# Kernel tuning notes

Hardware: AMD Instinct MI355X
Metric: run time of the kernel (lower is better)

The kernel has to match this reference:

```python
"""One inference step (DEPTH=1 layer) of a hybrid decoder with parallel head groups (Hymba-style).

Each layer is one mixer sub-layer with sandwich RMSNorm and adaLN conditioning:
  shift, scale, gate = Linear(SiLU(c))
  h   = RMSNorm_pre(x) * (1 + scale) + shift
  P   = h @ w_in -> [u_a | v_a | z_a | x_b | z_b]   (single combined input projection)
  A: chunked gMLP spatial gating, 8 heads x 128 ch: y_a = u_a * (tril(W_s[h]) LN(v_a) + b_s[h]) * SiLU(z_a)
  B: S5 diagonal SSM, 64 channel groups x 16 ch, each group a 64-dim complex state (ZOH),
     y_b = GLU(Re(C h_t) + D*x_b) * SiLU(z_b)
  o   = concat(y_a, y_b) @ w_out
  out = x + gate * RMSNorm_post(o)

Inputs:
  x_prompt (BATCH, SEQ, D_MODEL), x_sample (DEC_BATCH, DEC_SEQ, D_MODEL)
  c_prompt (BATCH, D_MODEL),      c_sample (DEC_BATCH, D_MODEL)
  state_b_re, state_b_im (DEC_BATCH, N_GROUPS_B, P_STATE): S5 complex state after PAST_LEN tokens
  then the shared weights.
Output tuple:
  y_prompt            (BATCH, SEQ, D_MODEL)
  y_sample            (DEC_BATCH, DEC_SEQ, D_MODEL)
  state_a_v_sample    (DEC_BATCH, DEC_SEQ, D_A)          normalised v rows of the new chunk started at PAST_LEN
  state_b_re_prompt   (BATCH, N_GROUPS_B, P_STATE)
  state_b_im_prompt   (BATCH, N_GROUPS_B, P_STATE)
  state_b_re_sample   (DEC_BATCH, N_GROUPS_B, P_STATE)
  state_b_im_sample   (DEC_BATCH, N_GROUPS_B, P_STATE)
"""
import math
import jax, jax.numpy as jnp
from jax import lax

D_MODEL = 2048
BATCH = 4
SEQ = 2048
DEPTH = 1
DEC_BATCH = 128
DEC_SEQ = 1

D_MIX = D_MODEL
D_A = D_MIX // 2
D_B = D_MIX - D_A
CHUNK = 128
HEAD_A = 128
N_HEADS_A = D_A // HEAD_A
GROUP_B = 16
N_GROUPS_B = D_B // GROUP_B
P_STATE = 64
D_IN = 3 * D_A + 2 * D_B
EPS = 1e-6
DT_MIN = 1e-3
DT_MAX = 1e-1


def rmsnorm(x, g):
    xf = x.astype(jnp.float32)
    r = xf * lax.rsqrt(jnp.mean(xf * xf, axis=-1, keepdims=True) + EPS)
    return (r * g.astype(jnp.float32)).astype(x.dtype)


def layernorm(x, g, b):
    xf = x.astype(jnp.float32)
    mu = jnp.mean(xf, axis=-1, keepdims=True)
    xc = xf - mu
    r = xc * lax.rsqrt(jnp.mean(xc * xc, axis=-1, keepdims=True) + EPS)
    return (r * g.astype(jnp.float32) + b.astype(jnp.float32)).astype(x.dtype)


def adaln(c, w_c, b_c):
    m = jax.nn.silu(c) @ w_c + b_c
    return jnp.split(m, 3, axis=-1)


def chunk_mix(v, w_s, b_s):
    """v: (N, L, H, dh), positions start at a multiple of CHUNK. Causal within-chunk mixing."""
    n, L, H, dh = v.shape
    n_chunks = -(-L // CHUNK)
    pad = n_chunks * CHUNK - L
    vp = jnp.pad(v, ((0, 0), (0, pad), (0, 0), (0, 0)))
    vc = vp.reshape(n, n_chunks, CHUNK, H, dh)
    ws = jnp.tril(w_s)
    out = jnp.einsum('hts,bcshd->bcthd', ws, vc) + b_s.T[None, None, :, :, None]
    return out.reshape(n, n_chunks * CHUNK, H, dh)[:, :L]


def s5_discretize(a_re, a_im, log_dt, b_re, b_im):
    """Zero-order hold: Abar = exp(dt A), Bbar = (Abar - 1) / A * B (complex, split re/im)."""
    a_re = a_re.astype(jnp.float32)
    a_im = a_im.astype(jnp.float32)
    dt = jnp.exp(log_dt.astype(jnp.float32))[:, None]
    mag = jnp.exp(dt * a_re)
    abar_re = mag * jnp.cos(dt * a_im)
    abar_im = mag * jnp.sin(dt * a_im)
    num_re = abar_re - 1.0
    num_im = abar_im
    den = a_re * a_re + a_im * a_im
    coef_re = (num_re * a_re + num_im * a_im) / den
    coef_im = (num_im * a_re - num_re * a_im) / den
    b_re = b_re.astype(jnp.float32)
    b_im = b_im.astype(jnp.float32)
    bbar_re = coef_re[..., None] * b_re - coef_im[..., None] * b_im
    bbar_im = coef_re[..., None] * b_im + coef_im[..., None] * b_re
    return abar_re, abar_im, bbar_re, bbar_im


def _scan_combine(e1, e2):
    a1r, a1i, b1r, b1i = e1
    a2r, a2i, b2r, b2i = e2
    ar = a2r * a1r - a2i * a1i
    ai = a2r * a1i + a2i * a1r
    br = a2r * b1r - a2i * b1i + b2r
    bi = a2r * b1i + a2i * b1r + b2i
    return ar, ai, br, bi


def s5_branch(xb, h0_re, h0_im, a_re, a_im, log_dt, b_re, b_im, c_re, c_im, d_skip, w_glu, b_glu):
    """xb: (N, L, G, 16) float32; h0: (N, G, P). Returns GLU output (N, L, G, 16) and final state."""
    abar_re, abar_im, bbar_re, bbar_im = s5_discretize(a_re, a_im, log_dt, b_re, b_im)
    bu_re = jnp.einsum('nlgc,gpc->nlgp', xb, bbar_re)
    bu_im = jnp.einsum('nlgc,gpc->nlgp', xb, bbar_im)
    bu_re = bu_re.at[:, 0].add(abar_re * h0_re - abar_im * h0_im)
    bu_im = bu_im.at[:, 0].add(abar_re * h0_im + abar_im * h0_re)
    ar = jnp.broadcast_to(abar_re, bu_re.shape)
    ai = jnp.broadcast_to(abar_im, bu_re.shape)
    _, _, h_re, h_im = lax.associative_scan(_scan_combine, (ar, ai, bu_re, bu_im), axis=1)
    d = d_skip.astype(jnp.float32).reshape(N_GROUPS_B, GROUP_B)
    y = (jnp.einsum('nlgp,gcp->nlgc', h_re, c_re.astype(jnp.float32))
         - jnp.einsum('nlgp,gcp->nlgc', h_im, c_im.astype(jnp.float32))
         + d * xb)
    g = jnp.einsum('nlgc,gce->nlge', y, w_glu.astype(jnp.float32)) + b_glu.astype(jnp.float32)
    y = g[..., :GROUP_B] * jax.nn.sigmoid(g[..., GROUP_B:])
    return y, h_re[:, -1], h_im[:, -1]


def hybrid_layer(x, c, h0_re, h0_im, w_c, b_c, g_pre, w_in, ln_v_g, ln_v_b, w_s, b_s,
                 a_re, a_im, log_dt, b_re, b_im, c_re, c_im, d_skip, w_glu, b_glu, w_out, g_post):
    n, L, _ = x.shape
    shift, scale, gate = adaln(c, w_c, b_c)
    h = rmsnorm(x, g_pre) * (1.0 + scale[:, None, :]) + shift[:, None, :]
    proj = h @ w_in
    u_a, v_a, z_a, x_b, z_b = jnp.split(
        proj, [D_A, 2 * D_A, 3 * D_A, 3 * D_A + D_B], axis=-1)
    v_a = layernorm(v_a, ln_v_g, ln_v_b)
    mix = chunk_mix(v_a.reshape(n, L, N_HEADS_A, HEAD_A), w_s, b_s).reshape(n, L, D_A)
    y_a = u_a * mix * jax.nn.silu(z_a)
    xb = x_b.reshape(n, L, N_GROUPS_B, GROUP_B).astype(jnp.float32)
    y_b, h_re, h_im = s5_branch(xb, h0_re, h0_im, a_re, a_im, log_dt, b_re, b_im,
                                c_re, c_im, d_skip, w_glu, b_glu)
    y_b = y_b.reshape(n, L, D_B).astype(x.dtype) * jax.nn.silu(z_b)
    o = jnp.concatenate([y_a, y_b], axis=-1) @ w_out
    out = x + gate[:, None, :] * rmsnorm(o, g_post)
    return out, v_a, h_re, h_im


def setup_inputs(seed: int = 0) -> dict:
    key = jax.random.key(seed)
    ks = jax.random.split(key, 32)
    f32 = jnp.float32
    nrm = lambda k, s: jax.random.normal(k, s, f32)
    x_prompt = nrm(ks[0], (BATCH, SEQ, D_MODEL))
    x_sample = nrm(ks[1], (DEC_BATCH, DEC_SEQ, D_MODEL))
    c_prompt = nrm(ks[2], (BATCH, D_MODEL))
    c_sample = nrm(ks[3], (DEC_BATCH, D_MODEL))
    state_b_re = 0.3 * nrm(ks[4], (DEC_BATCH, N_GROUPS_B, P_STATE))
    state_b_im = 0.3 * nrm(ks[5], (DEC_BATCH, N_GROUPS_B, P_STATE))
    w_c = 0.2 * nrm(ks[6], (D_MODEL, 3 * D_MODEL)) * D_MODEL ** -0.5
    b_c = 0.02 * nrm(ks[7], (3 * D_MODEL,))
    g_pre = 1.0 + 0.05 * nrm(ks[8], (D_MODEL,))
    w_in = nrm(ks[9], (D_MODEL, D_IN)) * D_MODEL ** -0.5
    ln_v_g = 1.0 + 0.05 * nrm(ks[10], (D_A,))
    ln_v_b = 0.02 * nrm(ks[11], (D_A,))
    w_s = nrm(ks[12], (N_HEADS_A, CHUNK, CHUNK)) * CHUNK ** -0.5
    b_s = 1.0 + 0.1 * nrm(ks[13], (N_HEADS_A, CHUNK))
    a_re = -0.5 + 0.01 * nrm(ks[14], (N_GROUPS_B, P_STATE))
    a_im = math.pi * jnp.arange(P_STATE, dtype=f32)[None, :] + 0.01 * nrm(ks[15], (N_GROUPS_B, P_STATE))
    log_dt = jax.random.uniform(ks[16], (N_GROUPS_B,), f32, math.log(DT_MIN), math.log(DT_MAX))
    b_scale = (2.0 * GROUP_B) ** -0.5
    b_re = b_scale * nrm(ks[17], (N_GROUPS_B, P_STATE, GROUP_B))
    b_im = b_scale * nrm(ks[18], (N_GROUPS_B, P_STATE, GROUP_B))
    c_scale = (2.0 * P_STATE) ** -0.5
    c_re = c_scale * nrm(ks[19], (N_GROUPS_B, GROUP_B, P_STATE))
    c_im = c_scale * nrm(ks[20], (N_GROUPS_B, GROUP_B, P_STATE))
    d_skip = nrm(ks[21], (D_B,))
    w_glu = nrm(ks[22], (N_GROUPS_B, GROUP_B, 2 * GROUP_B)) * GROUP_B ** -0.5
    b_glu = 0.02 * nrm(ks[23], (N_GROUPS_B, 2 * GROUP_B))
    w_out = nrm(ks[24], (D_MIX, D_MODEL)) * D_MIX ** -0.5
    g_post = 1.0 + 0.05 * nrm(ks[25], (D_MODEL,))
    return {"x_prompt": x_prompt, "x_sample": x_sample, "c_prompt": c_prompt, "c_sample": c_sample,
            "state_b_re": state_b_re, "state_b_im": state_b_im,
            "w_c": w_c, "b_c": b_c, "g_pre": g_pre, "w_in": w_in, "ln_v_g": ln_v_g, "ln_v_b": ln_v_b,
            "w_s": w_s, "b_s": b_s, "a_re": a_re, "a_im": a_im, "log_dt": log_dt,
            "b_re": b_re, "b_im": b_im, "c_re": c_re, "c_im": c_im, "d_skip": d_skip,
            "w_glu": w_glu, "b_glu": b_glu, "w_out": w_out, "g_post": g_post}


def reference(x_prompt, x_sample, c_prompt, c_sample, state_b_re, state_b_im,
              w_c, b_c, g_pre, w_in, ln_v_g, ln_v_b, w_s, b_s, a_re, a_im, log_dt,
              b_re, b_im, c_re, c_im, d_skip, w_glu, b_glu, w_out, g_post):
    y_prompt = x_prompt
    y_sample = x_sample
    for layer in range(DEPTH):
        h0_re_p = jnp.zeros((x_prompt.shape[0], N_GROUPS_B, P_STATE), jnp.float32)
        h0_im_p = jnp.zeros((x_prompt.shape[0], N_GROUPS_B, P_STATE), jnp.float32)
        y_prompt, _, hp_re, hp_im = hybrid_layer(
            y_prompt, c_prompt, h0_re_p, h0_im_p, w_c, b_c, g_pre, w_in, ln_v_g, ln_v_b, w_s, b_s,
            a_re, a_im, log_dt, b_re, b_im, c_re, c_im, d_skip, w_glu, b_glu, w_out, g_post)
        y_sample, v_s, hs_re, hs_im = hybrid_layer(
            y_sample, c_sample, state_b_re.astype(jnp.float32), state_b_im.astype(jnp.float32),
            w_c, b_c, g_pre, w_in, ln_v_g, ln_v_b, w_s, b_s,
            a_re, a_im, log_dt, b_re, b_im, c_re, c_im, d_skip, w_glu, b_glu, w_out, g_post)
    return (y_prompt, y_sample, v_s, hp_re, hp_im, hs_re, hs_im)
```

## Files before the change

### kernel.hip

```cpp
#include <hip/hip_runtime.h>
#include <cstdio>
#include <cstdint>

#ifndef MK_N_LAUNCHES
#define MK_N_LAUNCHES 1
#endif

namespace pg8 {
#define PG8_LAS __attribute__((address_space(3)))
typedef unsigned short bf16_t;
typedef short bf16x8 __attribute__((ext_vector_type(8)));
typedef float f32x4 __attribute__((ext_vector_type(4)));
typedef unsigned u32x4 __attribute__((ext_vector_type(4)));
constexpr int BM = 256, BK = 64, HALF = 128, HTB = HALF * BK * 2  , STAGE_BYTES = 8 * HTB, NXCD = 8, WGM = 8;

__host__ __device__ __forceinline__ int lds_byte(int r, int c) { const int st = (r >> 4) * 2 + (c >> 5), rr = r & 15, cc = c & 31, ob = rr * 64 + cc * 2; return st * 1024 + (ob ^ (((ob >> 9) & 1) << 5)); }
__host__ __device__ __forceinline__ void stage_rc(int b, int& R, int& C) { const int st = b / 1024, sb = b % 1024, swz = sb ^ (((sb >> 9) & 1) << 5); R = (st >> 1) * 16 + swz / 64; C = (st & 1) * 32 + (swz % 64) / 2; }
__host__ __device__ __forceinline__ int perm32(int rho) { const int n = rho >> 4, i = rho & 15; return 8 * (i >> 2) + 4 * n + (i & 3); }

struct Unit { int pm, pn; };
struct Gemm { const bf16_t* A; const bf16_t* Bt; int M, N, K; };

struct StaticOrder {
    int nM, nN, nwg, G, c;
// ... 270 lines not shown
            asm volatile("s_waitcnt vmcnt(0)" ::: "memory");
        }
    }
    __syncthreads();
}

enum { I_XP = 0, I_XS, I_CP, I_CS, I_SRE, I_SIM, I_WC, I_BC, I_GPRE, I_WIN, I_LNG, I_LNB, I_WS, I_BS, I_ARE, I_AIM, I_LOGDT, I_BRE, I_BIM, I_CRE, I_CIM, I_DSKIP, I_WGLU, I_BGLU, I_WOUT, I_GPOST, N_IN };
struct Args { const float* in[N_IN]; float* out; unsigned char* ws; int ph_lo, ph_hi; };
struct Ctx { int tid, lane, wave, vcu, G; LAS unsigned char* lds; };

__device__ __forceinline__ float wave_sum(float v) {
#pragma unroll
    for (int o = 1; o < 64; o <<= 1) v += __shfl_xor(v, o);
    return v;
}

__device__ __forceinline__ double d_exp(double x) {
    const double k = __builtin_rint(x * 1.4426950408889634);
    const double r = (x - k * 0.6931471803691238) - k * 1.9082149292705877e-10;
    double p = 1.0 / 6227020800.0;
    p = p * r + 1.0 / 479001600.0; p = p * r + 1.0 / 39916800.0; p = p * r + 1.0 / 3628800.0; p = p * r + 1.0 / 362880.0; p = p * r + 1.0 / 40320.0;
    p = p * r + 1.0 / 5040.0; p = p * r + 1.0 / 720.0; p = p * r + 1.0 / 120.0; p = p * r + 1.0 / 24.0; p = p * r + 1.0 / 6.0; p = p * r + 0.5; p = p * r + 1.0; p = p * r + 1.0;
    const long long bits = ((long long)k + 1023ll) << 52;
    return p * __longlong_as_double(bits);
}
__device__ __forceinline__ void d_sincos(double th, double& s, double& c) {
    const double n = __builtin_rint(th * 0.63661977236758134);
    const double y = (th - n * 1.57079632673412561417) - n * 6.07710050650619224932e-11;
    const double z = y * y;
    double ps = -1.0 / 1307674368000.0; ps = ps * z + 1.0 / 6227020800.0; ps = ps * z - 1.0 / 39916800.0; ps = ps * z + 1.0 / 362880.0; ps = ps * z - 1.0 / 5040.0; ps = ps * z + 1.0 / 120.0; ps = ps * z - 1.0 / 6.0;
    const double sy = y + y * z * ps;
    double pc = 1.0 / 20922789888000.0; pc = pc * z - 1.0 / 87178291200.0; pc = pc * z + 1.0 / 479001600.0; pc = pc * z - 1.0 / 3628800.0; pc = pc * z + 1.0 / 40320.0; pc = pc * z - 1.0 / 720.0; pc = pc * z + 1.0 / 24.0; pc = pc * z - 0.5;
    const double cy = 1.0 + z * pc;
    const int q = (int)((long long)n & 3ll);
    s = (q == 0) ? sy : (q == 1) ? cy : (q == 2) ? -sy : -cy;
    c = (q == 0) ? cy : (q == 1) ? -sy : (q == 2) ? -cy : sy;
}

__device__ __forceinline__ void p0_transpose_item(const float* W, int K, int N, bf16* WT, LAS float* scr, int item, int lane) {
    const int nblk = N / 32, kb = item / nblk, nb = item % nblk, k0 = 64 * kb, n0 = 32 * nb;
#pragma unroll 8
    for (int i = 0; i < 32; ++i) { const int kk = 2 * i + (lane >> 5); scr[kk * 33 + (lane & 31)] = W[(size_t)(k0 + kk) * N + n0 + (lane & 31)]; }
    LDS_WAIT(); asm volatile("" ::: "memory");
    const int c = lane & 7;
#pragma unroll
    for (int j = 0; j < 4; ++j) { const int n = (lane >> 3) + 8 * j; const LAS float* s = scr + (8 * c) * 33 + n;
        v4u o; o.x = pk2(s[0 * 33], s[1 * 33]); o.y = pk2(s[2 * 33], s[3 * 33]); o.z = pk2(s[4 * 33], s[5 * 33]); o.w = pk2(s[6 * 33], s[7 * 33]);
        *(GAS v4u*)(WT + (size_t)(n0 + n) * K + k0 + 8 * c) = o; }
    LDS_WAIT(); asm volatile("" ::: "memory");
}
__device__ __forceinline__ void p0_prologue(const Args& a, const Ctx& C) {
    unsigned char* ws = a.ws;
    const int gt = C.vcu * 512 + C.tid, NT = C.G * 512;
    { unsigned* SC = (unsigned*)(ws + WS_SC); const float* cp = a.in[I_CP]; const float* cs = a.in[I_CS];
      for (int i = gt; i < 144 * 1024; i += NT) { const int m = i >> 10, k = (i & 1023) * 2; float c0 = 0.f, c1 = 0.f;
          if (m < NBATCH) { c0 = cp[m * DM + k]; c1 = cp[m * DM + k + 1]; } else if (m < NCOND) { c0 = cs[(m - NBATCH) * DM + k]; c1 = cs[(m - NBATCH) * DM + k + 1]; }
          const float s0 = c0 / (1.0f + expf(-c0)), s1 = c1 / (1.0f + expf(-c1));
          SC[i] = (m < NCOND) ? pk2(s0, s1) : 0u; } }
    { float* ABAR = (float*)(ws + WS_S5C + S5C_ABAR); float* A16 = (float*)(ws + WS_S5C + S5C_A16); float* A256 = (float*)(ws + WS_S5C + S5C_A256); bf16* BBAR = (bf16*)(ws + WS_S5C + S5C_BBAR);
      for (int i = gt; i < NG * PST; i += NT) { const int g = i >> 6, p = i & 63;
          const double are = (double)a.in[I_ARE][i], aim = (double)a.in[I_AIM][i], dt = d_exp((double)a.in[I_LOGDT][g]);
          double s, c; d_sincos(dt * aim, s, c); const double mag = d_exp(dt * are), abr = mag * c, abi = mag * s;
          ABAR[2 * i] = (float)abr; ABAR[2 * i + 1] = (float)abi;
          { double s2, c2; d_sincos(16.0 * dt * aim, s2, c2); const double m2 = d_exp(16.0 * dt * are); A16[2 * i] = (float)(m2 * c2); A16[2 * i + 1] = (float)(m2 * s2); }
          { double s2, c2; d_sincos(256.0 * dt * aim, s2, c2); const double m2 = d_exp(256.0 * dt * are); A256[2 * i] = (float)(m2 * c2); A256[2 * i + 1] = (float)(m2 * s2); }
          const double nr = abr - 1.0, ni = abi, den = are * are + aim * aim, cr = (nr * are + ni * aim) / den, ci = (ni * are - nr * aim) / den;
          const float* br = a.in[I_BRE] + (size_t)i * 16; const float* bi = a.in[I_BIM] + (size_t)i * 16;
          bf16* o_re = BBAR + (((size_t)g * 8 + 2 * (p >> 4)) * 16 + (p & 15)) * 16; bf16* o_im = o_re + 256;
#pragma unroll
          for (int ch = 0; ch < 16; ch += 2) { const double b0r = br[ch], b0i = bi[ch], b1r = br[ch + 1], b1i = bi[ch + 1];
              *(unsigned*)(o_re + ch) = pk2((float)(cr * b0r - ci * b0i), (float)(cr * b1r - ci * b1i));
              *(unsigned*)(o_im + ch) = pk2((float)(cr * b0i + ci * b0r), (float)(cr * b1i + ci * b1r)); } } }
    { LAS float* scr = (LAS float*)(C.lds + C.wave * 16384);
      const int gw = C.vcu * NWAVES + C.wave, NGW = C.G * NWAVES;
      constexpr int I_1 = (DM / 64) * (DIN / 32), I_2 = (DM / 64) * (DM / 32);
      for (int it = gw; it < I_1 + I_2; it += NGW) {
          if (it < I_1) p0_transpose_item(a.in[I_WIN], DM, DIN, (bf16*)(ws + WS_WIN), scr, it, C.lane);
          else p0_transpose_item(a.in[I_WOUT], DM, DM, (bf16*)(ws + WS_WOUT), scr, it - I_1, C.lane); } }
}

__device__ __forceinline__ void p1_adaln(const Args& a, const Ctx& C) {
    const float* wc = a.in[I_WC]; const float* bc = a.in[I_BC];
    const bf16* SC = (const bf16*)(a.ws + WS_SC); float* MOD = (float*)(a.ws + WS_MOD);
    LAS float* R = (LAS float*)C.lds;
    LAS bf16* T = (LAS bf16*)(C.lds + 18432 + C.wave * 2304);
    const int lane = C.lane, fr = lane & 15, fq = lane >> 4;
    for (int task = C.vcu; task < 192; task += C.G) {
        const int n0 = 32 * task, kb = 256 * C.wave;
        for (int i = C.tid; i < 144 * 32; i += 512) R[i] = 0.f;
        f32x4 acc[9][2];
#pragma unroll
        for (int mi = 0; mi < 9; ++mi) { acc[mi][0] = (f32x4){0.f, 0.f, 0.f, 0.f}; acc[mi][1] = (f32x4){0.f, 0.f, 0.f, 0.f}; }
        const float* wbase = wc + (size_t)(kb + (lane >> 3)) * 6144 + n0 + (lane & 7) * 4;
        const bf16* abase = SC + (size_t)fr * DM + kb + 8 * fq;
        f32x4 w0[4], w1[4], w2[4];
#pragma unroll
        for (int i = 0; i < 4; ++i) { w0[i] = *(const f32x4*)(wbase + (size_t)(8 * i) * 6144); w1[i] = *(const f32x4*)(wbase + (size_t)(32 + 8 * i) * 6144); }
        __syncthreads();
#pragma unroll 1
        for (int ks = 0; ks < 8; ++ks) {
            { const int kn = (ks + 2 < 8) ? ks + 2 : 7; const float* wp = wbase + (size_t)(32 * kn) * 6144;
#pragma unroll
              for (int i = 0; i < 4; ++i) w2[i] = *(const f32x4*)(wp + (size_t)(8 * i) * 6144); }
            bf16x8 af[9];
            { const bf16* ap = abase + 32 * ks;
#pragma unroll
              for (int mi = 0; mi < 9; ++mi) af[mi] = *(const bf16x8*)(ap + (size_t)(16 * mi) * DM); }
#pragma unroll
            for (int i = 0; i < 4; ++i) { const f32x4 v = w0[i]; v2u w; w.x = pk2(v[0], v[1]); w.y = pk2(v[2], v[3]);
                *(LAS v2u*)(T + ((lane >> 3) + 8 * i) * 36 + (lane & 7) * 4) = w; }
            LDS_WAIT();
            bf16x8 bfr[2];
#pragma unroll
            for (int ni = 0; ni < 2; ++ni)
#pragma unroll
                for (int e = 0; e < 8; ++e) bfr[ni][e] = (short)T[(8 * fq + e) * 36 + 16 * ni + fr];
            LDS_WAIT();
#pragma unroll
            for (int mi = 0; mi < 9; ++mi)
#pragma unroll
                for (int ni = 0; ni < 2; ++ni) acc[mi][ni] = __builtin_amdgcn_mfma_f32_16x16x32_bf16(af[mi], bfr[ni], acc[mi][ni], 0, 0, 0);
#pragma unroll
            for (int i = 0; i < 4; ++i) { w0[i] = w1[i]; w1[i] = w2[i]; }
        }
#pragma unroll
        for (int mi = 0; mi < 9; ++mi)
#pragma unroll
            for (int ni = 0; ni < 2; ++ni)
#pragma unroll
                for (int r = 0; r < 4; ++r) atomicAdd((float*)(R + (16 * mi + 4 * fq + r) * 32 + 16 * ni + fr), acc[mi][ni][r]);
        __syncthreads();
        for (int i = C.tid; i < NCOND * 32; i += 512) { const int m = i >> 5, n = i & 31; MOD[(size_t)m * 6144 + n0 + n] = R[i] + bc[n0 + n]; }
        __syncthreads();
    }
}

__device__ __forceinline__ void p2_prenorm(const Args& a, const Ctx& C) {
    const float* MOD = (const float*)(a.ws + WS_MOD); bf16* H = (bf16*)(a.ws + WS_H); const float* gp = a.in[I_GPRE];
    const int gw = C.vcu * NWAVES + C.wave, NGW = C.G * NWAVES, lane = C.lane;
    for (int r = gw; r < MP; r += NGW) {
        GAS v2u* o8 = (GAS v2u*)(H + (size_t)r * DM) + lane;
        if (r >= MTOK) {
#pragma unroll
            for (int j = 0; j < 8; ++j) o8[64 * j] = (v2u){0u, 0u};
            continue; }
        const float* xrow = (r < NBATCH * SEQ) ? a.in[I_XP] + (size_t)r * DM : a.in[I_XS] + (size_t)(r - NBATCH * SEQ) * DM;
        const int b = (r < NBATCH * SEQ) ? (r >> 11) : NBATCH + (r - NBATCH * SEQ);
        const float* shift = MOD + (size_t)b * 6144; const float* scale = shift + DM;
        f32x4 v[8]; float s = 0.f;
#pragma unroll
        for (int j = 0; j < 8; ++j) { v[j] = ((const f32x4*)xrow)[lane + 64 * j]; s += (v[j][0] * v[j][0] + v[j][1] * v[j][1]) + (v[j][2] * v[j][2] + v[j][3] * v[j][3]); }
        const float rinv = 1.0f / sqrtf(wave_sum(s) * (1.0f / DM) + EPS);
#pragma unroll
        for (int j = 0; j < 8; ++j) { const int c4 = lane + 64 * j; const f32x4 g = ((const f32x4*)gp)[c4], sc = ((const f32x4*)scale)[c4], sh = ((const f32x4*)shift)[c4];
            const f32x4 h = v[j] * rinv * g * (sc + 1.0f) + sh;
            o8[64 * j] = (v2u){pk2(h[0], h[1]), pk2(h[2], h[3])}; }
    }
}

__device__ __forceinline__ bf16x8 pack8(f32x4 lo, f32x4 hi) { v4u w; w.x = pk2(lo[0], lo[1]); w.y = pk2(lo[2], lo[3]); w.z = pk2(hi[0], hi[1]); w.w = pk2(hi[2], hi[3]); return __builtin_bit_cast(bf16x8, w); }
__device__ __forceinline__ bf16x8 pack4z(f32x4 lo) { v4u w; w.x = pk2(lo[0], lo[1]); w.y = pk2(lo[2], lo[3]); w.z = 0u; w.w = 0u; return __builtin_bit_cast(bf16x8, w); }
__device__ __forceinline__ bf16x8 raw4z(v2u x) { v4u w; w.x = x.x; w.y = x.y; w.z = 0u; w.w = 0u; return __builtin_bit_cast(bf16x8, w); }
#define MFMA16(A, B, Cc) __builtin_amdgcn_mfma_f32_16x16x32_bf16((A), (B), (Cc), 0, 0, 0)

struct S5C { f32x4 ar[4], ai[4]; bf16x8 Bf[8], Cf[4], Wv, Wg; f32x4 dsk, bv, bg; };
__device__ __forceinline__ void s5_load_consts(S5C& K, const Args& a, int g, int lane) {
    const int fr = lane & 15, q = lane >> 4;
    const float* ABAR = (const float*)(a.ws + WS_S5C + S5C_ABAR) + (size_t)g * 128;
    const bf16* BBAR = (const bf16*)(a.ws + WS_S5C + S5C_BBAR) + (size_t)g * 2048;
#pragma unroll
    for (int j = 0; j < 4; ++j) { const f32x4 x0 = *(const f32x4*)(ABAR + 2 * (16 * j + 4 * q)), x1 = *(const f32x4*)(ABAR + 2 * (16 * j + 4 * q) + 4);
        K.ar[j] = (f32x4){x0[0], x0[2], x1[0], x1[2]}; K.ai[j] = (f32x4){x0[1], x0[3], x1[1], x1[3]}; }
#pragma unroll
    for (int mt = 0; mt < 8; ++mt) K.Bf[mt] = raw4z(*(const v2u*)(BBAR + (mt * 16 + fr) * 16 + 4 * q));
    const float* cre = a.in[I_CRE] + ((size_t)g * 16 + fr) * 64; const float* cim = a.in[I_CIM] + ((size_t)g * 16 + fr) * 64;
#pragma unroll
    for (int j = 0; j < 4; ++j) { const f32x4 r4 = *(const f32x4*)(cre + 16 * j + 4 * q), i4 = *(const f32x4*)(cim + 16 * j + 4 * q); K.Cf[j] = pack8(r4, -i4); }
    const float* wg = a.in[I_WGLU] + (size_t)g * 512;
    { f32x4 v, gt;
#pragma unroll
      for (int e = 0; e < 4; ++e) { v[e] = wg[(4 * q + e) * 32 + fr]; gt[e] = wg[(4 * q + e) * 32 + 16 + fr]; }
      K.Wv = pack4z(v); K.Wg = pack4z(gt); }
    K.dsk = *(const f32x4*)(a.in[I_DSKIP] + g * 16 + 4 * q);
    K.bv = *(const f32x4*)(a.in[I_BGLU] + g * 32 + 4 * q); K.bg = *(const f32x4*)(a.in[I_BGLU] + g * 32 + 16 + 4 * q);
}
#define S5_UPDATE(K, hre, him, xq) do { const bf16x8 xb_ = raw4z(xq); \
    _Pragma("unroll") for (int j = 0; j < 4; ++j) { const f32x4 cre_ = K.ar[j] * hre[j] - K.ai[j] * him[j], cim_ = K.ar[j] * him[j] + K.ai[j] * hre[j]; \
        hre[j] = MFMA16(K.Bf[2 * j], xb_, cre_); him[j] = MFMA16(K.Bf[2 * j + 1], xb_, cim_); } } while (0)
__device__ __forceinline__ v2u s5_output(const S5C& K, const f32x4 (&hre)[4], const f32x4 (&him)[4], v2u xq, v2u zq) {
    f32x4 y = (f32x4){0.f, 0.f, 0.f, 0.f};
#pragma unroll
    for (int j = 0; j < 4; ++j) y = MFMA16(K.Cf[j], pack8(hre[j], him[j]), y);
    const f32x4 xf = (f32x4){bf_lo(xq.x), bf_hi(xq.x), bf_lo(xq.y), bf_hi(xq.y)};
    y = y + K.dsk * xf;
    const bf16x8 yb = pack4z(y);
    const f32x4 gv = MFMA16(K.Wv, yb, K.bv), gg = MFMA16(K.Wg, yb, K.bg);
    const f32x4 zf = (f32x4){bf_lo(zq.x), bf_hi(zq.x), bf_lo(zq.y), bf_hi(zq.y)};
    f32x4 o;
#pragma unroll
    for (int r = 0; r < 4; ++r) o[r] = gv[r] * __builtin_amdgcn_rcpf(1.0f + __expf(-gg[r])) * zf[r];
    return (v2u){pk2(o[0], o[1]), pk2(o[2], o[3])};
}

__device__ __forceinline__ void s5_prompt_task(const Args& a, const Ctx& C, int b, int g) {
    const bf16* PROJ = (const bf16*)(a.ws + WS_PROJ); bf16* Y = (bf16*)(a.ws + WS_Y);
    LAS unsigned char* XS = C.lds;
    LAS float* SH = (LAS float*)(C.lds + 65536);
    LAS float* TW = (LAS float*)(C.lds + 65536 + 128 * 132 * 4);
    const int lane = C.lane, n = lane & 15, q = lane >> 4, w = C.wave;
    const size_t row0 = (size_t)b * SEQ;
    __syncthreads();
    for (int i = C.tid; i < 4096; i += 512) { const int tok = i >> 1, hf = i & 1;
        *(LAS v4u*)(XS + tok * 32 + hf * 16) = *(const v4u*)(PROJ + (row0 + tok) * DIN + 3072 + g * 16 + hf * 8); }
    S5C K; s5_load_consts(K, a, g, lane);
    __syncthreads();
    const int chunk = 16 * w + n;
    f32x4 hre[4], him[4];
#pragma unroll
    for (int j = 0; j < 4; ++j) { hre[j] = (f32x4){0.f, 0.f, 0.f, 0.f}; him[j] = (f32x4){0.f, 0.f, 0.f, 0.f}; }
    for (int t = 0; t < 16; ++t) { const v2u xq = *(const LAS v2u*)(XS + (16 * chunk + t) * 32 + q * 8); S5_UPDATE(K, hre, him, xq); }
#pragma unroll
    for (int j = 0; j < 4; ++j) { LAS float* d = SH + chunk * 132 + 2 * (16 * j + 4 * q);
        *(LAS f32x4*)d = (f32x4){hre[j][0], him[j][0], hre[j][1], him[j][1]}; *(LAS f32x4*)(d + 4) = (f32x4){hre[j][2], him[j][2], hre[j][3], him[j][3]}; }
    LDS_WAIT();
    { const float* A16 = (const float*)(a.ws + WS_S5C + S5C_A16) + (size_t)g * 128; const float* A256 = (const float*)(a.ws + WS_S5C + S5C_A256) + (size_t)g * 128;
      const float a16r = A16[2 * lane], a16i = A16[2 * lane + 1], a256r = A256[2 * lane], a256i = A256[2 * lane + 1];
      float tr = 0.f, ti = 0.f;
      for (int i = 0; i < 16; ++i) { const float sr = SH[(16 * w + i) * 132 + 2 * lane], si = SH[(16 * w + i) * 132 + 2 * lane + 1];
          const float nr = a16r * tr - a16i * ti + sr, ni = a16r * ti + a16i * tr + si; tr = nr; ti = ni; }
      TW[w * 128 + 2 * lane] = tr; TW[w * 128 + 2 * lane + 1] = ti;
      __syncthreads();
      float hr = 0.f, hi = 0.f;
      for (int v = 0; v < w; ++v) { const float sr = TW[v * 128 + 2 * lane], si = TW[v * 128 + 2 * lane + 1];
          const float nr = a256r * hr - a256i * hi + sr, ni = a256r * hi + a256i * hr + si; hr = nr; hi = ni; }
      for (int i = 0; i < 16; ++i) { LAS float* s = SH + (16 * w + i) * 132 + 2 * lane; const float sr = s[0], si = s[1];
          s[0] = hr; s[1] = hi;
          const float nr = a16r * hr - a16i * hi + sr, ni = a16r * hi + a16i * hr + si; hr = nr; hi = ni; }
      if (w == 7) { a.out[OUT_HPRE + ((size_t)b * NG + g) * PST + lane] = hr; a.out[OUT_HPIM + ((size_t)b * NG + g) * PST + lane] = hi; }
      LDS_WAIT(); }
#pragma unroll
    for (int j = 0; j < 4; ++j) { const LAS float* s = SH + chunk * 132 + 2 * (16 * j + 4 * q); const f32x4 x0 = *(const LAS f32x4*)s, x1 = *(const LAS f32x4*)(s + 4);
        hre[j] = (f32x4){x0[0], x0[2], x1[0], x1[2]}; him[j] = (f32x4){x0[1], x0[3], x1[1], x1[3]}; }
    for (int t = 0; t < 16; ++t) { const int tok = 16 * chunk + t;
        const v2u xq = *(const LAS v2u*)(XS + tok * 32 + q * 8);
        const v2u zq = *(const v2u*)(PROJ + (row0 + tok) * DIN + 4096 + g * 16 + 4 * q);
        S5_UPDATE(K, hre, him, xq);
        *(v2u*)(Y + (row0 + tok) * DM + DA + g * 16 + 4 * q) = s5_output(K, hre, him, xq, zq); }
}
__device__ __forceinline__ void s5_sample_task(const Args& a, int rb, int g, int lane) {
    const bf16* PROJ = (const bf16*)(a.ws + WS_PROJ); bf16* Y = (bf16*)(a.ws + WS_Y);
    const int n = lane & 15, q = lane >> 4, i = 16 * rb + n; const size_t row = (size_t)NBATCH * SEQ + i;
    S5C K; s5_load_consts(K, a, g, lane);
    f32x4 hre[4], him[4];
    const float* sre = a.in[I_SRE] + ((size_t)i * NG + g) * PST; const float* sim = a.in[I_SIM] + ((size_t)i * NG + g) * PST;
#pragma unroll
    for (int j = 0; j < 4; ++j) { hre[j] = *(const f32x4*)(sre + 16 * j + 4 * q); him[j] = *(const f32x4*)(sim + 16 * j + 4 * q); }
    const v2u xq = *(const v2u*)(PROJ + row * DIN + 3072 + g * 16 + 4 * q), zq = *(const v2u*)(PROJ + row * DIN + 4096 + g * 16 + 4 * q);
    S5_UPDATE(K, hre, him, xq);
    float* ore = a.out + OUT_HSRE + ((size_t)i * NG + g) * PST; float* oim = a.out + OUT_HSIM + ((size_t)i * NG + g) * PST;
#pragma unroll
    for (int j = 0; j < 4; ++j) { *(f32x4*)(ore + 16 * j + 4 * q) = hre[j]; *(f32x4*)(oim + 16 * j + 4 * q) = him[j]; }
    *(v2u*)(Y + row * DM + DA + g * 16 + 4 * q) = s5_output(K, hre, him, xq, zq);
}
__device__ __forceinline__ void gmlp_tile(const Args& a, const Ctx& C, int c, int hd) {
    const bf16* PROJ = (const bf16*)(a.ws + WS_PROJ); bf16* Y = (bf16*)(a.ws + WS_Y);
    const float* VST = (const float*)(a.ws + WS_CTL) + CW_VSTAT;
    const int lane = C.lane, fr = lane & 15, q = lane >> 4, w = C.wave;
    const size_t T0 = (size_t)c * 128; const int ch = hd * 128 + 16 * w + fr;
    const float lg = a.in[I_LNG][ch], lb = a.in[I_LNB][ch];
    bf16x8 af[4];
#pragma unroll
    for (int ks = 0; ks < 4; ++ks) { f32x4 lo, hi;
#pragma unroll
        for (int e = 0; e < 8; ++e) { const size_t row = T0 + 32 * ks + 8 * q + e;
            const float s1 = ld_agent_f32(VST + 2 * row), s2 = ld_agent_f32(VST + 2 * row + 1);
            const float mu = s1 * (1.0f / DA), var = s2 * (1.0f / DA) - mu * mu, rs = 1.0f / sqrtf(var + EPS);
            const float v = __uint_as_float((unsigned)PROJ[row * DIN + DA + ch] << 16);
            const float x = (v - mu) * rs * lg + lb; if (e < 4) lo[e] = x; else hi[e - 4] = x; }
        af[ks] = pack8(lo, hi); }
    const float* W = a.in[I_WS] + (size_t)hd * 128 * 128;
    f32x4 acc[8];
#pragma unroll
    for (int nt = 0; nt < 8; ++nt) { acc[nt] = (f32x4){0.f, 0.f, 0.f, 0.f};
        const int t = 16 * nt + fr;
#pragma unroll
        for (int ks = 0; ks <= nt / 2; ++ks) { const int s0 = 32 * ks + 8 * q; f32x4 lo = *(const f32x4*)(W + t * 128 + s0), hi = *(const f32x4*)(W + t * 128 + s0 + 4);
#pragma unroll
            for (int e = 0; e < 4; ++e) { lo[e] = (s0 + e <= t) ? lo[e] : 0.f; hi[e] = (s0 + 4 + e <= t) ? hi[e] : 0.f; }
            acc[nt] = MFMA16(af[ks], pack8(lo, hi), acc[nt]); } }
    const int chs = hd * 128 + 16 * w + 4 * q;
#pragma unroll
    for (int nt = 0; nt < 8; ++nt) { const int t = 16 * nt + fr; const size_t row = T0 + t; const float bs = a.in[I_BS][hd * 128 + t];
        const v2u uq = *(const v2u*)(PROJ + row * DIN + chs), zq = *(const v2u*)(PROJ + row * DIN + 2 * DA + chs);
        const float o0 = bf_lo(uq.x) * (acc[nt][0] + bs) * bf_lo(zq.x), o1 = bf_hi(uq.x) * (acc[nt][1] + bs) * bf_hi(zq.x);
        const float o2 = bf_lo(uq.y) * (acc[nt][2] + bs) * bf_lo(zq.y), o3 = bf_hi(uq.y) * (acc[nt][3] + bs) * bf_hi(zq.y);
        *(v2u*)(Y + row * DM + chs) = (v2u){pk2(o0, o1), pk2(o2, o3)}; }
}
__device__ __forceinline__ void p4_mixers(const Args& a, const Ctx& C) {
    const bf16* PROJ = (const bf16*)(a.ws + WS_PROJ); bf16* Y = (bf16*)(a.ws + WS_Y);
    const float* VST = (const float*)(a.ws + WS_CTL) + CW_VSTAT;
    const int gt = C.vcu * 512 + C.tid, NT = C.G * 512;
    for (int i = gt; i < (MP - MTOK) * DM / 8; i += NT) ((v4u*)(Y + (size_t)MTOK * DM))[i] = (v4u){0u, 0u, 0u, 0u};
    for (int i = gt; i < DEC * DA / 4; i += NT) { const int r = i >> 8, c4 = (i & 255) * 4, hd = c4 >> 7; const size_t row = (size_t)NBATCH * SEQ + r;
        const float s1 = ld_agent_f32(VST + 2 * row), s2 = ld_agent_f32(VST + 2 * row + 1);
        const float mu = s1 * (1.0f / DA), var = s2 * (1.0f / DA) - mu * mu, rs = 1.0f / sqrtf(var + EPS);
        const v2u vq = *(const v2u*)(PROJ + row * DIN + DA + c4), uq = *(const v2u*)(PROJ + row * DIN + c4), zq = *(const v2u*)(PROJ + row * DIN + 2 * DA + c4);
        const f32x4 lg = *(const f32x4*)(a.in[I_LNG] + c4), lb = *(const f32x4*)(a.in[I_LNB] + c4);
        const f32x4 vf = (f32x4){bf_lo(vq.x), bf_hi(vq.x), bf_lo(vq.y), bf_hi(vq.y)}, uf = (f32x4){bf_lo(uq.x), bf_hi(uq.x), bf_lo(uq.y), bf_hi(uq.y)}, zf = (f32x4){bf_lo(zq.x), bf_hi(zq.x), bf_lo(zq.y), bf_hi(zq.y)};
        const f32x4 ln = (vf - mu) * rs * lg + lb;
        *(f32x4*)(a.out + OUT_VS + (size_t)r * DA + c4) = ln;
        const float w00 = a.in[I_WS][(size_t)hd * 128 * 128], bs0 = a.in[I_BS][hd * 128];
        const f32x4 o = uf * (ln * w00 + bs0) * zf;
        *(v2u*)(Y + row * DM + c4) = (v2u){pk2(o[0], o[1]), pk2(o[2], o[3])}; }
    if (C.wave < 2) { for (int wt = C.vcu * 2 + C.wave; wt < 8 * NG; wt += C.G * 2) s5_sample_task(a, wt >> 6, wt & 63, C.lane); }
    for (int tt = C.vcu; tt < 512; tt += C.G) gmlp_tile(a, C, tt >> 3, tt & 7);
    for (int tt = C.vcu; tt < NBATCH * NG; tt += C.G) s5_prompt_task(a, C, tt >> 6, tt & 63);
}

__device__ __forceinline__ void p6_final(const Args& a, const Ctx& C) {
    const float* MOD = (const float*)(a.ws + WS_MOD); const bf16* O = (const bf16*)(a.ws + WS_O); const float* OSQ = (const float*)(a.ws + WS_CTL) + CW_OSQ; const float* gpost = a.in[I_GPOST];
    const int gw = C.vcu * NWAVES + C.wave, NGW = C.G * NWAVES, lane = C.lane;
    for (int r = gw; r < MTOK; r += NGW) {
        const float* xrow = (r < NBATCH * SEQ) ? a.in[I_XP] + (size_t)r * DM : a.in[I_XS] + (size_t)(r - NBATCH * SEQ) * DM;
        const int b = (r < NBATCH * SEQ) ? (r >> 11) : NBATCH + (r - NBATCH * SEQ);
        const float* gate = MOD + (size_t)b * 6144 + 2 * DM;
        const float rinv = 1.0f / sqrtf(ld_agent_f32(OSQ + r) * (1.0f / DM) + EPS);
        const v4u* orow = (const v4u*)(O + (size_t)r * DM); float* outr = a.out + (size_t)r * DM;
#pragma unroll
        for (int j = 0; j < 4; ++j) { const int c8 = lane + 64 * j; const v4u ov = orow[c8];
            const f32x4 x0 = ((const f32x4*)xrow)[2 * c8], x1 = ((const f32x4*)xrow)[2 * c8 + 1], g0 = ((const f32x4*)gate)[2 * c8], g1 = ((const f32x4*)gate)[2 * c8 + 1], p0 = ((const f32x4*)gpost)[2 * c8], p1 = ((const f32x4*)gpost)[2 * c8 + 1];
            const f32x4 o0 = (f32x4){bf_lo(ov.x), bf_hi(ov.x), bf_lo(ov.y), bf_hi(ov.y)}, o1 = (f32x4){bf_lo(ov.z), bf_hi(ov.z), bf_lo(ov.w), bf_hi(ov.w)};
            ((f32x4*)outr)[2 * c8] = x0 + g0 * (o0 * rinv * p0); ((f32x4*)outr)[2 * c8 + 1] = x1 + g1 * (o1 * rinv * p1); }
    }
}

__global__ void __launch_bounds__(NWAVES * 64, 2) hymba_fwd(Args args) {
    extern __shared__ __attribute__((aligned(16))) unsigned char lds_raw[];
    Ctx C; C.lds = (LAS unsigned char*)lds_raw;
    C.tid = threadIdx.x; C.lane = C.tid & 63; C.wave = __builtin_amdgcn_readfirstlane(C.tid >> 6);
    C.G = gridDim.x; { const int bx = blockIdx.x; C.vcu = (C.G % 8 == 0) ? (bx % 8) * (C.G / 8) + bx / 8 : bx; }
    gu32* ctl = (gu32*)(args.ws + WS_CTL);
    volatile LAS unsigned* MISC = (volatile LAS unsigned*)(C.lds + MISC_OFF);
    for (int u = C.tid; u < (LDS_BYTES - LDSCTL_OFF) / 4; u += NWAVES * 64) ((LAS unsigned*)(C.lds + LDSCTL_OFF))[u] = 0u;
    __syncthreads();
    XcdBarrier bar; bar.bar = (unsigned*)(ctl + CW_BAR); bar.x = 0; bar.st = nullptr;
    if (N_LAUNCHES != PER_PHASE) bar = xcd_barrier_post((unsigned*)(ctl + CW_BAR), MISC + 8);
    const int lo = args.ph_lo, hi = args.ph_hi;
#define IN(k) (lo <= (k) && (k) < hi)
#define SEAM(k) do { if (IN(k) && IN((k) + 1)) xcd_barrier(bar); } while (0)
    if (IN(0)) { p0_prologue(args, C); SEAM(0); }
    if (IN(1)) { p1_adaln(args, C); SEAM(1); }
    if (IN(2)) { p2_prenorm(args, C); SEAM(2); }
    if (IN(3)) {
        pg8::Gemm g{(const bf16*)(args.ws + WS_H), (const bf16*)(args.ws + WS_WIN), MP, DIN, DM}; pg8::StaticOrder S; S.init(MP, DIN, C.G, (int)blockIdx.x);
        pg8::EpiProj E{(bf16*)(args.ws + WS_PROJ), (float*)(args.ws + WS_CTL) + CW_VSTAT};
        pg8::gemm_phase<pg8::EpiProj, pg8::StaticOrder, true, true>(C.lds, g, S, E);
        SEAM(3);
    }
    if (IN(4)) { p4_mixers(args, C); SEAM(4); }
    if (IN(5)) {
        pg8::Gemm g{(const bf16*)(args.ws + WS_Y), (const bf16*)(args.ws + WS_WOUT), MP, DM, DM}; pg8::StaticOrder S; S.init(MP, DM, C.G, (int)blockIdx.x);
        pg8::EpiO E{(bf16*)(args.ws + WS_O), (float*)(args.ws + WS_CTL) + CW_OSQ};
        pg8::gemm_phase<pg8::EpiO, pg8::StaticOrder, true, true>(C.lds, g, S, E);
        SEAM(5);
    }
    if (IN(6)) { p6_final(args, C); }
#undef IN
#undef SEAM
}

extern "C" void kernel_launch(void* const* d_in, const int* in_sizes, int n_in, void* d_out, int out_size, void* d_ws, size_t ws_size, hipStream_t stream) {
    static int grid = 0;
    if (grid == 0) {
        if (n_in != N_IN || ws_size < WS_END) { fprintf(stderr, "kernel_launch: built for %d inputs and >= %zu bytes of workspace; got %d, %zu\n", (int)N_IN, (size_t)WS_END, n_in, ws_size); grid = -1; return; }
        int dev = 0, cus = 0, per_cu = 0;
        if (hipGetDevice(&dev) != hipSuccess || hipDeviceGetAttribute(&cus, hipDeviceAttributeMultiprocessorCount, dev) != hipSuccess) { grid = -1; return; }
        if (hipFuncSetAttribute((const void*)hymba_fwd, hipFuncAttributeMaxDynamicSharedMemorySize, LDS_BYTES) != hipSuccess) { fprintf(stderr, "kernel_launch: hipFuncSetAttribute failed\n"); grid = -1; return; }
        if (hipOccupancyMaxActiveBlocksPerMultiprocessor(&per_cu, (const void*)hymba_fwd, NWAVES * 64, LDS_BYTES) != hipSuccess || per_cu < 1) { fprintf(stderr, "kernel_launch: occupancy query reports %d workgroups per CU\n", per_cu); }
        (void)hipGetLastError();
        grid = cus;
    }
    if (grid < 0) return;
    if (hipMemsetAsync((char*)d_ws + WS_CTL, 0, CTL_ZERO_BYTES, stream) != hipSuccess) return;
    Args a{};
    for (int i = 0; i < N_IN; ++i) a.in[i] = (const float*)d_in[i];
    a.out = (float*)d_out; a.ws = (unsigned char*)d_ws;
    if (N_LAUNCHES == 1) { a.ph_lo = 0; a.ph_hi = PER_PHASE; hipLaunchKernelGGL(hymba_fwd, dim3(grid), dim3(NWAVES * 64), LDS_BYTES, stream, a); }
    else { for (int li = 0; li < PER_PHASE; ++li) { a.ph_lo = li; a.ph_hi = li + 1; hipLaunchKernelGGL(hymba_fwd, dim3(grid), dim3(NWAVES * 64), LDS_BYTES, stream, a); } }
}
```

Measured before the change: 530.6 us.

## Restructure adaLN reduction, pad S5 LDS, prefetch z, hoist LN stats, use rsq

The adaLN GEMM now runs a 4-stage unrolled weight prefetch and loads A fragments per step. The cross-wave split-K reduction goes through a plain LDS sum instead of LDS float atomics. The S5 prompt scan pads its LDS token layout to avoid bank conflicts and prefetches the z operand from global memory ahead of use. gMLP tiles compute the LayerNorm mean and rstd once per row into LDS instead of each lane reloading them, and several 1/sqrt calls become hardware rsq. Together these target latency stalls and redundant loads, at the cost of extra syncthreads, more registers and slightly different rounding from rsq.

```diff
diff --git a/kernel.hip b/kernel.hip
--- a/kernel.hip
+++ b/kernel.hip
@@ -376,56 +376,53 @@
 __device__ __forceinline__ void p1_adaln(const Args& a, const Ctx& C) {
     const float* wc = a.in[I_WC]; const float* bc = a.in[I_BC];
     const bf16* SC = (const bf16*)(a.ws + WS_SC); float* MOD = (float*)(a.ws + WS_MOD);
-    LAS float* R = (LAS float*)C.lds;
     LAS bf16* T = (LAS bf16*)(C.lds + 18432 + C.wave * 2304);
     const int lane = C.lane, fr = lane & 15, fq = lane >> 4;
     for (int task = C.vcu; task < 192; task += C.G) {
         const int n0 = 32 * task, kb = 256 * C.wave;
-        for (int i = C.tid; i < 144 * 32; i += 512) R[i] = 0.f;
         f32x4 acc[9][2];
 #pragma unroll
         for (int mi = 0; mi < 9; ++mi) { acc[mi][0] = (f32x4){0.f, 0.f, 0.f, 0.f}; acc[mi][1] = (f32x4){0.f, 0.f, 0.f, 0.f}; }
-        const float* wbase = wc + (size_t)(kb + (lane >> 3)) * 6144 + n0 + (lane & 7) * 4;
-        const bf16* abase = SC + (size_t)fr * DM + kb + 8 * fq;
-        f32x4 w0[4], w1[4], w2[4];
-#pragma unroll
-        for (int i = 0; i < 4; ++i) { w0[i] = *(const f32x4*)(wbase + (size_t)(8 * i) * 6144); w1[i] = *(const f32x4*)(wbase + (size_t)(32 + 8 * i) * 6144); }
+        const char* wu = (const char*)(wc + (size_t)kb * 6144 + n0);
+        const unsigned wvo = (unsigned)(((lane >> 3) * 6144 + (lane & 7) * 4) * 4);
+        const char* au = (const char*)(SC + kb);
+        const unsigned avo = (unsigned)((fr * DM + 8 * fq) * 2);
+#define P1_LDW(dst, s_) do { const int s__ = (s_) < 8 ? (s_) : 7; _Pragma("unroll") for (int i = 0; i < 4; ++i) dst[i] = *(const f32x4*)(wu + (size_t)(32 * s__ + 8 * i) * 24576 + wvo); } while (0)
+#define P1_LDA(dst, s_) do { const int s__ = (s_) < 8 ? (s_) : 7; _Pragma("unroll") for (int mi = 0; mi < 9; ++mi) dst[mi] = *(const bf16x8*)(au + (size_t)(16 * mi) * (DM * 2) + 64 * s__ + avo); } while (0)
+#define P1_STEP(wcur, acur) do { \
+            _Pragma("unroll") for (int i = 0; i < 4; ++i) { const f32x4 v = wcur[i]; v2u w; w.x = pk2(v[0], v[1]); w.y = pk2(v[2], v[3]); \
+                *(LAS v2u*)(T + ((lane >> 3) + 8 * i) * 36 + (lane & 7) * 4) = w; } \
+            LDS_WAIT(); \
+            bf16x8 bfr[2]; \
+            _Pragma("unroll") for (int ni = 0; ni < 2; ++ni) _Pragma("unroll") for (int e = 0; e < 8; ++e) bfr[ni][e] = (short)T[(8 * fq + e) * 36 + 16 * ni + fr]; \
+            LDS_WAIT(); \
+            _Pragma("unroll") for (int mi = 0; mi < 9; ++mi) _Pragma("unroll") for (int ni = 0; ni < 2; ++ni) acc[mi][ni] = __builtin_amdgcn_mfma_f32_16x16x32_bf16(acur[mi], bfr[ni], acc[mi][ni], 0, 0, 0); } while (0)
+        f32x4 w0[4], w1[4], w2[4], w3[4]; bf16x8 a0[9];
+        P1_LDW(w0, 0); P1_LDW(w1, 1); P1_LDW(w2, 2);
         __syncthreads();
 #pragma unroll 1
-        for (int ks = 0; ks < 8; ++ks) {
-            { const int kn = (ks + 2 < 8) ? ks + 2 : 7; const float* wp = wbase + (size_t)(32 * kn) * 6144;
-#pragma unroll
-              for (int i = 0; i < 4; ++i) w2[i] = *(const f32x4*)(wp + (size_t)(8 * i) * 6144); }
-            bf16x8 af[9];
-            { const bf16* ap = abase + 32 * ks;
-#pragma unroll
-              for (int mi = 0; mi < 9; ++mi) af[mi] = *(const bf16x8*)(ap + (size_t)(16 * mi) * DM); }
-#pragma unroll
-            for (int i = 0; i < 4; ++i) { const f32x4 v = w0[i]; v2u w; w.x = pk2(v[0], v[1]); w.y = pk2(v[2], v[3]);
-                *(LAS v2u*)(T + ((lane >> 3) + 8 * i) * 36 + (lane & 7) * 4) = w; }
-            LDS_WAIT();
-            bf16x8 bfr[2];
-#pragma unroll
-            for (int ni = 0; ni < 2; ++ni)
-#pragma unroll
-                for (int e = 0; e < 8; ++e) bfr[ni][e] = (short)T[(8 * fq + e) * 36 + 16 * ni + fr];
-            LDS_WAIT();
-#pragma unroll
-            for (int mi = 0; mi < 9; ++mi)
-#pragma unroll
-                for (int ni = 0; ni < 2; ++ni) acc[mi][ni] = __builtin_amdgcn_mfma_f32_16x16x32_bf16(af[mi], bfr[ni], acc[mi][ni], 0, 0, 0);
-#pragma unroll
-            for (int i = 0; i < 4; ++i) { w0[i] = w1[i]; w1[i] = w2[i]; }
+        for (int o = 0; o < 8; o += 4) {
+            P1_LDA(a0, o);     P1_LDW(w3, o + 3); P1_STEP(w0, a0);
+            P1_LDA(a0, o + 1); P1_LDW(w0, o + 4); P1_STEP(w1, a0);
+            P1_LDA(a0, o + 2); P1_LDW(w1, o + 5); P1_STEP(w2, a0);
+            P1_LDA(a0, o + 3); P1_LDW(w2, o + 6); P1_STEP(w3, a0);
         }
-#pragma unroll
-        for (int mi = 0; mi < 9; ++mi)
-#pragma unroll
-            for (int ni = 0; ni < 2; ++ni)
-#pragma unroll
-                for (int r = 0; r < 4; ++r) atomicAdd((float*)(R + (16 * mi + 4 * fq + r) * 32 + 16 * ni + fr), acc[mi][ni][r]);
-        __syncthreads();
-        for (int i = C.tid; i < NCOND * 32; i += 512) { const int m = i >> 5, n = i & 31; MOD[(size_t)m * 6144 + n0 + n] = R[i] + bc[n0 + n]; }
-        __syncthreads();
+#undef P1_LDW
+#undef P1_LDA
+#undef P1_STEP
+        LAS f32x4* SL = (LAS f32x4*)(C.lds + 40960);
+#pragma unroll
+        for (int hf = 0; hf < 2; ++hf) { const int m0 = hf * 5, nm = hf ? 4 : 5;
+#pragma unroll
+            for (int ml = 0; ml < 5; ++ml) if (ml < nm) { SL[((C.wave * 5 + ml) * 2 + 0) * 64 + lane] = acc[m0 + ml][0]; SL[((C.wave * 5 + ml) * 2 + 1) * 64 + lane] = acc[m0 + ml][1]; }
+            __syncthreads();
+            for (int it = C.tid; it < nm * 128; it += 512) { const int ml = it >> 7, ni = (it >> 6) & 1, ln = it & 63; f32x4 sum = SL[((0 * 5 + ml) * 2 + ni) * 64 + ln];
+#pragma unroll
+                for (int w = 1; w < 8; ++w) sum += SL[((w * 5 + ml) * 2 + ni) * 64 + ln];
+                const int n = n0 + 16 * ni + (ln & 15), mrow = 16 * (m0 + ml) + 4 * (ln >> 4); const float bias = bc[n];
+#pragma unroll
+                for (int r = 0; r < 4; ++r) if (mrow + r < NCOND) MOD[(size_t)(mrow + r) * 6144 + n] = sum[r] + bias; }
+            __syncthreads(); }
     }
 }
 
@@ -444,7 +441,7 @@
         f32x4 v[8]; float s = 0.f;
 #pragma unroll
         for (int j = 0; j < 8; ++j) { v[j] = ((const f32x4*)xrow)[lane + 64 * j]; s += (v[j][0] * v[j][0] + v[j][1] * v[j][1]) + (v[j][2] * v[j][2] + v[j][3] * v[j][3]); }
-        const float rinv = 1.0f / sqrtf(wave_sum(s) * (1.0f / DM) + EPS);
+        const float rinv = __builtin_amdgcn_rsqf(wave_sum(s) * (1.0f / DM) + EPS);
 #pragma unroll
         for (int j = 0; j < 8; ++j) { const int c4 = lane + 64 * j; const f32x4 g = ((const f32x4*)gp)[c4], sc = ((const f32x4*)scale)[c4], sh = ((const f32x4*)shift)[c4];
             const f32x4 h = v[j] * rinv * g * (sc + 1.0f) + sh;
@@ -499,23 +496,27 @@
 __device__ __forceinline__ void s5_prompt_task(const Args& a, const Ctx& C, int b, int g) {
     const bf16* PROJ = (const bf16*)(a.ws + WS_PROJ); bf16* Y = (bf16*)(a.ws + WS_Y);
     LAS unsigned char* XS = C.lds;
-    LAS float* SH = (LAS float*)(C.lds + 65536);
-    LAS float* TW = (LAS float*)(C.lds + 65536 + 128 * 132 * 4);
+    LAS float* SH = (LAS float*)(C.lds + 67584);
+    LAS float* TW = (LAS float*)(C.lds + 67584 + 128 * 132 * 4);
     const int lane = C.lane, n = lane & 15, q = lane >> 4, w = C.wave;
     const size_t row0 = (size_t)b * SEQ;
     __syncthreads();
     for (int i = C.tid; i < 4096; i += 512) { const int tok = i >> 1, hf = i & 1;
-        *(LAS v4u*)(XS + tok * 32 + hf * 16) = *(const v4u*)(PROJ + (row0 + tok) * DIN + 3072 + g * 16 + hf * 8); }
+        *(LAS v4u*)(XS + tok * 32 + (tok >> 4) * 16 + hf * 16) = *(const v4u*)(PROJ + (row0 + tok) * DIN + 3072 + g * 16 + hf * 8); }
     S5C K; s5_load_consts(K, a, g, lane);
     __syncthreads();
     const int chunk = 16 * w + n;
     f32x4 hre[4], him[4];
 #pragma unroll
     for (int j = 0; j < 4; ++j) { hre[j] = (f32x4){0.f, 0.f, 0.f, 0.f}; him[j] = (f32x4){0.f, 0.f, 0.f, 0.f}; }
-    for (int t = 0; t < 16; ++t) { const v2u xq = *(const LAS v2u*)(XS + (16 * chunk + t) * 32 + q * 8); S5_UPDATE(K, hre, him, xq); }
+    const LAS unsigned char* xsl = XS + chunk * 528 + q * 8;
+    for (int t = 0; t < 16; ++t) { const v2u xq = *(const LAS v2u*)(xsl + t * 32); S5_UPDATE(K, hre, him, xq); }
 #pragma unroll
     for (int j = 0; j < 4; ++j) { LAS float* d = SH + chunk * 132 + 2 * (16 * j + 4 * q);
         *(LAS f32x4*)d = (f32x4){hre[j][0], him[j][0], hre[j][1], him[j][1]}; *(LAS f32x4*)(d + 4) = (f32x4){hre[j][2], him[j][2], hre[j][3], him[j][3]}; }
+    v2u zq[4];
+#pragma unroll
+    for (int t = 0; t < 4; ++t) zq[t] = *(const v2u*)(PROJ + (row0 + 16 * chunk + t) * DIN + 4096 + g * 16 + 4 * q);
     LDS_WAIT();
     { const float* A16 = (const float*)(a.ws + WS_S5C + S5C_A16) + (size_t)g * 128; const float* A256 = (const float*)(a.ws + WS_S5C + S5C_A256) + (size_t)g * 128;
       const float a16r = A16[2 * lane], a16i = A16[2 * lane + 1], a256r = A256[2 * lane], a256i = A256[2 * lane + 1];
@@ -535,11 +536,15 @@
 #pragma unroll
     for (int j = 0; j < 4; ++j) { const LAS float* s = SH + chunk * 132 + 2 * (16 * j + 4 * q); const f32x4 x0 = *(const LAS f32x4*)s, x1 = *(const LAS f32x4*)(s + 4);
         hre[j] = (f32x4){x0[0], x0[2], x1[0], x1[2]}; him[j] = (f32x4){x0[1], x0[3], x1[1], x1[3]}; }
-    for (int t = 0; t < 16; ++t) { const int tok = 16 * chunk + t;
-        const v2u xq = *(const LAS v2u*)(XS + tok * 32 + q * 8);
-        const v2u zq = *(const v2u*)(PROJ + (row0 + tok) * DIN + 4096 + g * 16 + 4 * q);
-        S5_UPDATE(K, hre, him, xq);
-        *(v2u*)(Y + (row0 + tok) * DM + DA + g * 16 + 4 * q) = s5_output(K, hre, him, xq, zq); }
+#pragma unroll 1
+    for (int t0 = 0; t0 < 16; t0 += 4) {
+#pragma unroll
+        for (int u = 0; u < 4; ++u) { const int t = t0 + u, tok = 16 * chunk + t;
+            const v2u xq = *(const LAS v2u*)(xsl + t * 32);
+            S5_UPDATE(K, hre, him, xq);
+            *(v2u*)(Y + (row0 + tok) * DM + DA + g * 16 + 4 * q) = s5_output(K, hre, him, xq, zq[u]);
+            const int tn = (t + 4 < 16) ? tok + 4 : tok;
+            zq[u] = *(const v2u*)(PROJ + (row0 + tn) * DIN + 4096 + g * 16 + 4 * q); } }
 }
 __device__ __forceinline__ void s5_sample_task(const Args& a, int rb, int g, int lane) {
     const bf16* PROJ = (const bf16*)(a.ws + WS_PROJ); bf16* Y = (bf16*)(a.ws + WS_Y);
@@ -562,13 +567,17 @@
     const int lane = C.lane, fr = lane & 15, q = lane >> 4, w = C.wave;
     const size_t T0 = (size_t)c * 128; const int ch = hd * 128 + 16 * w + fr;
     const float lg = a.in[I_LNG][ch], lb = a.in[I_LNB][ch];
+    LAS float* ST = (LAS float*)C.lds;
+    __syncthreads();
+    if (C.tid < 128) { const size_t row = T0 + C.tid; const float s1 = ld_agent_f32(VST + 2 * row), s2 = ld_agent_f32(VST + 2 * row + 1);
+        const float mu = s1 * (1.0f / DA), var = s2 * (1.0f / DA) - mu * mu; ST[2 * C.tid] = mu; ST[2 * C.tid + 1] = __builtin_amdgcn_rsqf(var + EPS); }
+    __syncthreads();
     bf16x8 af[4];
 #pragma unroll
     for (int ks = 0; ks < 4; ++ks) { f32x4 lo, hi;
 #pragma unroll
-        for (int e = 0; e < 8; ++e) { const size_t row = T0 + 32 * ks + 8 * q + e;
-            const float s1 = ld_agent_f32(VST + 2 * row), s2 = ld_agent_f32(VST + 2 * row + 1);
-            const float mu = s1 * (1.0f / DA), var = s2 * (1.0f / DA) - mu * mu, rs = 1.0f / sqrtf(var + EPS);
+        for (int e = 0; e < 8; ++e) { const int sl = 32 * ks + 8 * q + e; const size_t row = T0 + sl;
+            const float mu = ST[2 * sl], rs = ST[2 * sl + 1];
             const float v = __uint_as_float((unsigned)PROJ[row * DIN + DA + ch] << 16);
             const float x = (v - mu) * rs * lg + lb; if (e < 4) lo[e] = x; else hi[e - 4] = x; }
         af[ks] = pack8(lo, hi); }
@@ -597,7 +606,7 @@
     for (int i = gt; i < (MP - MTOK) * DM / 8; i += NT) ((v4u*)(Y + (size_t)MTOK * DM))[i] = (v4u){0u, 0u, 0u, 0u};
     for (int i = gt; i < DEC * DA / 4; i += NT) { const int r = i >> 8, c4 = (i & 255) * 4, hd = c4 >> 7; const size_t row = (size_t)NBATCH * SEQ + r;
         const float s1 = ld_agent_f32(VST + 2 * row), s2 = ld_agent_f32(VST + 2 * row + 1);
-        const float mu = s1 * (1.0f / DA), var = s2 * (1.0f / DA) - mu * mu, rs = 1.0f / sqrtf(var + EPS);
+        const float mu = s1 * (1.0f / DA), var = s2 * (1.0f / DA) - mu * mu, rs = __builtin_amdgcn_rsqf(var + EPS);
         const v2u vq = *(const v2u*)(PROJ + row * DIN + DA + c4), uq = *(const v2u*)(PROJ + row * DIN + c4), zq = *(const v2u*)(PROJ + row * DIN + 2 * DA + c4);
         const f32x4 lg = *(const f32x4*)(a.in[I_LNG] + c4), lb = *(const f32x4*)(a.in[I_LNB] + c4);
         const f32x4 vf = (f32x4){bf_lo(vq.x), bf_hi(vq.x), bf_lo(vq.y), bf_hi(vq.y)}, uf = (f32x4){bf_lo(uq.x), bf_hi(uq.x), bf_lo(uq.y), bf_hi(uq.y)}, zf = (f32x4){bf_lo(zq.x), bf_hi(zq.x), bf_lo(zq.y), bf_hi(zq.y)};
@@ -618,7 +627,7 @@
         const float* xrow = (r < NBATCH * SEQ) ? a.in[I_XP] + (size_t)r * DM : a.in[I_XS] + (size_t)(r - NBATCH * SEQ) * DM;
         const int b = (r < NBATCH * SEQ) ? (r >> 11) : NBATCH + (r - NBATCH * SEQ);
         const float* gate = MOD + (size_t)b * 6144 + 2 * DM;
-        const float rinv = 1.0f / sqrtf(ld_agent_f32(OSQ + r) * (1.0f / DM) + EPS);
+        const float rinv = __builtin_amdgcn_rsqf(ld_agent_f32(OSQ + r) * (1.0f / DM) + EPS);
         const v4u* orow = (const v4u*)(O + (size_t)r * DM); float* outr = a.out + (size_t)r * DM;
 #pragma unroll
         for (int j = 0; j < 4; ++j) { const int c8 = lane + 64 * j; const v4u ov = orow[c8];
```

Result: faster. 480.0 us (-9.5%).
